# Performance work log

Hardware: AMD Instinct MI355X
Metric: run time of the kernel (lower is better)

The kernel has to match this reference:

```python
import math
import jax, jax.numpy as jnp
from jax import lax
import numpy as np

D_MODEL = 1024
BATCH = 8
SEQ = 2048
DEPTH = 2
DEC_BATCH = 128
DEC_SEQ = 8

GLA_HEADS = 4
GLA_DK = D_MODEL // 8
GLA_DV = D_MODEL // 4
GLA_GATE_RANK = 16
GLA_GATE_NORM = 16.0
GLA_CHUNK = 64
RWKV_HEAD = 64
RWKV_HEADS = D_MODEL // RWKV_HEAD
RWKV_WIDTH = RWKV_HEADS * RWKV_HEAD
RWKV_DECAY_LORA = 64
RWKV_A_LORA = 64
RWKV_G_LORA = 128
RWKV_GN_EPS = 64e-5
LRU_WIDTH = D_MODEL
LRU_BLOCKS = 8
LRU_BLOCK = LRU_WIDTH // LRU_BLOCKS
LRU_C = 8.0
CONV_W = 4
SSD_INNER = D_MODEL
SSD_HEADDIM = 64
SSD_HEADS = SSD_INNER // SSD_HEADDIM
SSD_GROUPS = 2
SSD_STATE = 128
SSD_CHUNK = 64
SSD_CONV_CH = SSD_INNER + 2 * SSD_GROUPS * SSD_STATE
D_FF = -(-8 * D_MODEL // (3 * 256)) * 256
NORM_EPS = 1e-6
GLA_COLS = 2 * GLA_HEADS * GLA_DK + 2 * GLA_HEADS * GLA_DV + GLA_GATE_RANK
RWKV_COLS = 3 * RWKV_WIDTH + RWKV_DECAY_LORA + RWKV_A_LORA + RWKV_G_LORA
IN0 = GLA_COLS + RWKV_COLS
MIX0 = GLA_HEADS * GLA_DV + RWKV_WIDTH
IN1 = 2 * LRU_WIDTH + SSD_INNER + SSD_CONV_CH + SSD_HEADS
MIX1 = LRU_WIDTH + SSD_INNER


def rmsnorm(x, g, eps=NORM_EPS):
    xf = x.astype(jnp.float32)
    y = xf * lax.rsqrt(jnp.mean(xf * xf, axis=-1, keepdims=True) + eps)
    return (y * g.astype(jnp.float32)).astype(x.dtype)


def split_cols(t, sizes):
    idx = np.cumsum(sizes)[:-1].tolist()
    return jnp.split(t, idx, axis=-1)


def pad_time(t, total):
    pad = total - t.shape[1]
    return jnp.pad(t, [(0, 0), (0, pad)] + [(0, 0)] * (t.ndim - 2))


def causal_dwconv(u, buf, w, b):
    t_len = u.shape[1]
    full = jnp.concatenate([buf.astype(u.dtype), u], axis=1)
    y = b
    for j in range(CONV_W):
        y = y + full[:, j:j + t_len] * w[j]
    return y, full[:, -(CONV_W - 1):]


def gla_chunked(q, k, v, log_a, s0):
    f32 = jnp.float32
    bsz, t_len, nh, _ = q.shape
    dv = v.shape[-1]
    c = min(GLA_CHUNK, t_len)
    n = -(-t_len // c)
    q, k, v, log_a = [pad_time(t.astype(f32), n * c).reshape(bsz, n, c, nh, t.shape[-1]) for t in (q, k, v, log_a)]
    b = jnp.cumsum(log_a, axis=2)
    b_last = b[:, :, -1]
    qd = q * jnp.exp(b)
    kd = k * jnp.exp(-b)
    mask = jnp.tril(jnp.ones((c, c), bool))
    scores = jnp.where(mask, jnp.einsum('bnihd,bnjhd->bnhij', qd, kd), 0.0)
    o_intra = jnp.einsum('bnhij,bnjhv->bnihv', scores, v)
    kc = k * jnp.exp(b_last[:, :, None] - b)
    d_state = jnp.einsum('bnjhd,bnjhv->bnhdv', kc, v)
    decay = jnp.exp(b_last)

    def step(s, inp):
        dec, ds = inp
        return s * dec[..., None] + ds, s

    s_fin, s_in = lax.scan(step, s0.astype(f32), (jnp.moveaxis(decay, 1, 0), jnp.moveaxis(d_state, 1, 0)))
    s_in = jnp.moveaxis(s_in, 0, 1)
    o = o_intra + jnp.einsum('bnihd,bnhdv->bnihv', qd, s_in)
    return o.reshape(bsz, n * c, nh, dv)[:, :t_len], s_fin


def rwkv7_scan(r, w, k, v, kk, a, s0):
    def step(s, inp):
        r_t, w_t, k_t, v_t, kk_t, a_t = inp
        sa = jnp.einsum('bhij,bhj->bhi', s, -kk_t)
        s = s * w_t[:, :, None, :] + sa[..., None] * (kk_t * a_t)[:, :, None, :] + v_t[..., None] * k_t[:, :, None, :]
        return s, jnp.einsum('bhij,bhj->bhi', s, r_t)

    xs = tuple(jnp.moveaxis(t, 1, 0) for t in (r, w, k, v, kk, a))
    s_fin, y = lax.scan(step, s0.astype(jnp.float32), xs)
    return jnp.moveaxis(y, 0, 1), s_fin


def ssd_chunked(x, dt, A, bm, cm, s0):
    f32 = jnp.float32
    bsz, t_len, nh, hp = x.shape
    ng, ns = bm.shape[2], bm.shape[3]
    hg = nh // ng
    c = min(SSD_CHUNK, t_len)
    n = -(-t_len // c)
    tot = n * c
    x = pad_time(x.astype(f32), tot).reshape(bsz, n, c, ng, hg, hp)
    dt = pad_time(dt.astype(f32), tot).reshape(bsz, n, c, ng, hg)
    bm = pad_time(bm.astype(f32), tot).reshape(bsz, n, c, ng, ns)
    cm = pad_time(cm.astype(f32), tot).reshape(bsz, n, c, ng, ns)
    cs = jnp.cumsum(dt * A.astype(f32).reshape(ng, hg), axis=2)
    seg = cs[:, :, :, None] - cs[:, :, None, :]
    mask = jnp.tril(jnp.ones((c, c), bool))[:, :, None, None]
    lmat = jnp.exp(jnp.where(mask, seg, -jnp.inf))
    xdt = x * dt[..., None]
    cb = jnp.einsum('bnigs,bnjgs->bngij', cm, bm)
    y_intra = jnp.einsum('bngij,bnijgh,bnjghp->bnighp', cb, lmat, xdt)
    cs_last = cs[:, :, -1]
    wts = jnp.exp(cs_last[:, :, None] - cs)
    d_state = jnp.einsum('bnjgs,bnjgh,bnjghp->bnghps', bm, wts, xdt)
    decay = jnp.exp(cs_last)

    def step(s, inp):
        dec, ds = inp
        return s * dec[..., None, None] + ds, s

    s_init = s0.astype(f32).reshape(bsz, ng, hg, hp, ns)
    s_fin, s_in = lax.scan(step, s_init, (jnp.moveaxis(decay, 1, 0), jnp.moveaxis(d_state, 1, 0)))
    s_in = jnp.moveaxis(s_in, 0, 1)
    y_inter = jnp.einsum('bnigs,bnigh,bnghps->bnighp', cm, jnp.exp(cs), s_in)
    y = (y_intra + y_inter).reshape(bsz, tot, nh, hp)[:, :t_len]
    return y, s_fin.reshape(bsz, nh, hp, ns)


def mix_ab(h, s_gla, s_rwkv, s_shift, w_in0, gla_w_a2, gla_b_a, gla_g_norm, rwkv_mu, rwkv_w0, rwkv_w2,
           rwkv_a0, rwkv_a2, rwkv_g2, rwkv_k_k, rwkv_k_a, rwkv_r_k, rwkv_ln_w, rwkv_ln_b, w_out0):
    f32 = jnp.float32
    bsz, t_len, _ = h.shape
    proj = h @ w_in0
    gla_cols, rwkv_cols = proj[..., :GLA_COLS], proj[..., GLA_COLS:]
    q, k, v, a_low, og = split_cols(gla_cols, [GLA_HEADS * GLA_DK, GLA_HEADS * GLA_DK, GLA_HEADS * GLA_DV,
                                              GLA_GATE_RANK, GLA_HEADS * GLA_DV])
    q = q.reshape(bsz, t_len, GLA_HEADS, GLA_DK) * (GLA_DK ** -0.5)
    k = k.reshape(bsz, t_len, GLA_HEADS, GLA_DK)
    v = v.reshape(bsz, t_len, GLA_HEADS, GLA_DV)
    log_a = jax.nn.log_sigmoid((a_low @ gla_w_a2 + gla_b_a).astype(f32)) / GLA_GATE_NORM
    log_a = log_a.reshape(bsz, t_len, GLA_HEADS, GLA_DK)
    o, s_gla_new = gla_chunked(q, k, v, log_a, s_gla)
    o = rmsnorm(o, gla_g_norm, 1e-5).reshape(bsz, t_len, GLA_HEADS * GLA_DV)
    o_gla = o * jax.nn.silu(og.astype(f32))
    prev = jnp.concatenate([s_shift[:, None].astype(rwkv_cols.dtype), rwkv_cols[:, :-1]], axis=1)
    mixed = rwkv_cols + (prev - rwkv_cols) * rwkv_mu
    r, kr, vr, w_low, a_lr, g_low = [t.astype(f32) for t in split_cols(
        mixed, [RWKV_WIDTH, RWKV_WIDTH, RWKV_WIDTH, RWKV_DECAY_LORA, RWKV_A_LORA, RWKV_G_LORA])]
    w = -jax.nn.softplus(-(rwkv_w0 + jnp.tanh(w_low) @ rwkv_w2)) - 0.5
    decay = jnp.exp(-jnp.exp(w))
    a = jax.nn.sigmoid(rwkv_a0 + a_lr @ rwkv_a2)
    g = jax.nn.sigmoid(g_low) @ rwkv_g2
    hd = lambda t: t.reshape(bsz, t_len, RWKV_HEADS, RWKV_HEAD)
    kk = hd(kr * rwkv_k_k)
    kk = kk / jnp.maximum(jnp.sqrt(jnp.sum(kk * kk, axis=-1, keepdims=True)), 1e-12)
    kr = kr * (1.0 + (a - 1.0) * rwkv_k_a)
    r_h, k_h, v_h = hd(r), hd(kr), hd(vr)
    y, s_rwkv_new = rwkv7_scan(r_h, hd(decay), k_h, v_h, kk, hd(a), s_rwkv)
    mu = jnp.mean(y, axis=-1, keepdims=True)
    var = jnp.mean(jnp.square(y - mu), axis=-1, keepdims=True)
    y = ((y - mu) * lax.rsqrt(var + RWKV_GN_EPS)).reshape(bsz, t_len, RWKV_WIDTH) * rwkv_ln_w + rwkv_ln_b
    bonus = jnp.sum(r_h * k_h * rwkv_r_k, axis=-1, keepdims=True) * v_h
    y_rwkv = (y + bonus.reshape(bsz, t_len, RWKV_WIDTH)) * g
    out = jnp.concatenate([o_gla, y_rwkv], axis=-1).astype(h.dtype) @ w_out0
    return out, s_gla_new, s_rwkv_new, rwkv_cols[:, -1]


def mix_cd(h, s_lru, s_lru_conv, s_ssd, s_ssd_conv, w_in1, lru_conv_w, lru_conv_b, lru_w_r, lru_b_r, lru_w_i,
           lru_b_i, lru_lambda, ssd_conv_w, ssd_conv_b, ssd_dt_bias, ssd_a_log, ssd_d, ssd_norm_w, w_out1):
    f32 = jnp.float32
    bsz, t_len, _ = h.shape
    proj = h @ w_in1
    gate_br, x_br, z, xbc, dt = split_cols(proj, [LRU_WIDTH, LRU_WIDTH, SSD_INNER, SSD_CONV_CH, SSD_HEADS])
    xc, lru_conv_new = causal_dwconv(x_br, s_lru_conv, lru_conv_w, lru_conv_b)
    xb = xc.astype(f32).reshape(bsz, t_len, LRU_BLOCKS, LRU_BLOCK)
    rg = jax.nn.sigmoid(jnp.einsum('btnd,nde->btne', xb, lru_w_r) + lru_b_r)
    ig = jax.nn.sigmoid(jnp.einsum('btnd,nde->btne', xb, lru_w_i) + lru_b_i)
    log_a = -LRU_C * rg * jax.nn.softplus(-lru_lambda.astype(f32).reshape(LRU_BLOCKS, LRU_BLOCK))
    a = jnp.exp(log_a).reshape(bsz, t_len, LRU_WIDTH)
    bterm = (jnp.sqrt(-jnp.expm1(2.0 * log_a)) * ig * xb).reshape(bsz, t_len, LRU_WIDTH)
    bterm = bterm.at[:, 0].add(a[:, 0] * s_lru.astype(f32))
    comb = lambda l, r: (l[0] * r[0], r[0] * l[1] + r[1])
    _, hseq = lax.associative_scan(comb, (a, bterm), axis=1)
    lru_out = hseq * jax.nn.gelu(gate_br.astype(f32))
    xbc_c, ssd_conv_new = causal_dwconv(xbc, s_ssd_conv, ssd_conv_w, ssd_conv_b)
    xbc_c = jax.nn.silu(xbc_c.astype(f32))
    xs, bm, cm = split_cols(xbc_c, [SSD_INNER, SSD_GROUPS * SSD_STATE, SSD_GROUPS * SSD_STATE])
# ... rest of the reference not shown
```

## Files before the change

### kernel.hip

```cpp
#include <hip/hip_runtime.h>
#include <hip/hip_cooperative_groups.h>
#include <cstdio>
namespace cg = cooperative_groups;

typedef unsigned short bf16_t;
typedef short bf16x8 __attribute__((ext_vector_type(8)));
typedef float f32x4 __attribute__((ext_vector_type(4)));

constexpr int DM = 1024;
constexpr int RP = 16384;
constexpr int MROWS = 17408;
constexpr int NSEQ = 136;
constexpr int LD0 = 6416, LD1 = 4624, DFF = 2816;
constexpr int C_Q = 0, C_K = 512, C_V = 1024, C_AL = 2048, C_OG = 2064;
constexpr int RW0 = 3088;
constexpr int C_R = RW0, C_KR = RW0 + 1024, C_VR = RW0 + 2048, C_LORA = RW0 + 3072;
constexpr int D_GATE = 0, D_XBR = 1024, D_Z = 2048, D_XBC = 3072, D_DT = 4608;

constexpr size_t O_Y = 0;
constexpr size_t O_PGLA = (size_t)MROWS * 1024;
constexpr size_t O_PRWKV = O_PGLA + 8ull * 4 * 128 * 256;
constexpr size_t O_PSHIFT = O_PRWKV + 8ull * 16 * 64 * 64;
constexpr size_t O_PLRU = O_PSHIFT + 8ull * 3328;
constexpr size_t O_PLRUC = O_PLRU + 8ull * 1024;
// ... 592 lines not shown
        for (int i = 0; i < 16; ++i) a += al[i] * wa2[i * 512 + k];
        const float la = -softplusf_(-a) * (1.f / 16.f);
        p->LA[(size_t)row * 512 + k] = f2bf(la);
      }
    }
  }
  for (int s = blockIdx.x; s < NSEQ; s += G) {
    const Seq q = get_seq(s);
    const bf16_t* pr = p->PROJ + (size_t)(q.row0 + q.T - 1) * LD0 + RW0;
    float* o = p->out + (q.sample ? O_SSHIFT + (size_t)q.b * 3328 : O_PSHIFT + (size_t)q.b * 3328);
    for (int j = tid; j < 3328; j += 256) o[j] = bf2f(pr[j]);
  }
}

#ifndef REP_SEL
#define REP_SEL -1
#endif
__device__ __forceinline__ int next_task(unsigned* ctr, char* smem, unsigned n) {
  int* st = (int*)(smem + 65024);
  __syncthreads();
  if (threadIdx.x == 0) *st = (int)atomicAdd(ctr, n);
  __syncthreads();
  return *st;
}

typedef float f32x2 __attribute__((ext_vector_type(2)));
__device__ __forceinline__ float dpp_f(float v, const int ctrl_sel) {
  int x = __float_as_int(v), r;
  if (ctrl_sel == 0) r = __builtin_amdgcn_update_dpp(0, x, 0xB1, 0xF, 0xF, true);
  else if (ctrl_sel == 1) r = __builtin_amdgcn_update_dpp(0, x, 0x4E, 0xF, 0xF, true);
  else if (ctrl_sel == 2) r = __builtin_amdgcn_update_dpp(0, x, 0x141, 0xF, 0xF, true);
  else r = __builtin_amdgcn_update_dpp(0, x, 0x140, 0xF, 0xF, true);
  return __int_as_float(r);
}
__device__ __forceinline__ float sum4(float v) { v += dpp_f(v, 0); v += dpp_f(v, 1); return v; }
__device__ __forceinline__ float sum8(float v) { v = sum4(v); v += dpp_f(v, 2); return v; }
__device__ __forceinline__ float wave_sum3(float v) {
  v = sum8(v); v += dpp_f(v, 3);
  const float a = __int_as_float(__builtin_amdgcn_readlane(__float_as_int(v), 0));
  const float b = __int_as_float(__builtin_amdgcn_readlane(__float_as_int(v), 16));
  const float c = __int_as_float(__builtin_amdgcn_readlane(__float_as_int(v), 32));
  const float d = __int_as_float(__builtin_amdgcn_readlane(__float_as_int(v), 48));
  return (a + b) + (c + d);
}
__device__ __forceinline__ float wave_sum2(float v) {
  v = sum8(v); v += dpp_f(v, 3);
  v += __shfl_xor(v, 16); v += __shfl_xor(v, 32);
  return v;
}

static __device__ __forceinline__ void gla_task(KP p, int s, int h, int cgp, char* smem) {
  float* sq = (float*)smem; float* sk = sq + 2048; float* sea = sk + 2048; float* sv = sea + 2048; float* so = sv + 512;
  const Seq q = get_seq(s);
  const int tid = threadIdx.x, c = tid >> 3, kg = tid & 7;
  const int stt = tid >> 4, skc = tid & 15;
  bf16_t* PROJ = p->PROJ; const bf16_t* LA = p->LA;
  const int nrep_ = q.T > 8 ? ((REP_SEL < 0 || REP_SEL == 0) ? p->rep_long : 1) : p->rep_short;
  for (int rep_ = 0; rep_ < nrep_; ++rep_) {
  const bool last_ = rep_ == nrep_ - 1;
  f32x2 S[8];
  if (q.sample) {
    const float* st = p->in[I_SGLA] + ((size_t)(q.b * 4 + h) * 128) * 256 + cgp * 32 + c;
#pragma unroll
    for (int i = 0; i < 8; ++i) { S[i].x = st[(size_t)(kg * 16 + 2 * i) * 256]; S[i].y = st[(size_t)(kg * 16 + 2 * i + 1) * 256]; }
  } else {
#pragma unroll
    for (int i = 0; i < 8; ++i) S[i] = (f32x2){0.f, 0.f};
  }
  const float qs = 0.08838834764831845f;
  uint4 uq = make_uint4(0, 0, 0, 0), uk = uq, ul = uq; unsigned uv = 0;
#define GLA_PREFETCH(T0)                                                                   \
  {                                                                                        \
    const int ns_ = min(16, q.T - (T0));                                                   \
    if (stt < ns_) {                                                                       \
      const size_t row_ = (size_t)(q.row0 + (T0) + stt);                                   \
      const bf16_t* pr_ = PROJ + row_ * LD0;                                               \
      uq = *(const uint4*)(pr_ + C_Q + h * 128 + skc * 8);                                 \
      uk = *(const uint4*)(pr_ + C_K + h * 128 + skc * 8);                                 \
      ul = *(const uint4*)(LA + row_ * 512 + h * 128 + skc * 8);                           \
      uv = *(const unsigned*)(pr_ + C_V + h * 256 + cgp * 32 + skc * 2);                   \
    }                                                                                      \
  }
  GLA_PREFETCH(0);
  for (int t0 = 0; t0 < q.T; t0 += 16) {
    const int ns = min(16, q.T - t0);
    __syncthreads();
    if (stt < ns) {
      f32x4* dq = (f32x4*)(sq + stt * 128 + skc * 8); f32x4* dk = (f32x4*)(sk + stt * 128 + skc * 8); f32x4* de = (f32x4*)(sea + stt * 128 + skc * 8);
      dq[0] = (f32x4){lo16(uq.x) * qs, hi16(uq.x) * qs, lo16(uq.y) * qs, hi16(uq.y) * qs};
      dq[1] = (f32x4){lo16(uq.z) * qs, hi16(uq.z) * qs, lo16(uq.w) * qs, hi16(uq.w) * qs};
      dk[0] = (f32x4){lo16(uk.x), hi16(uk.x), lo16(uk.y), hi16(uk.y)};
      dk[1] = (f32x4){lo16(uk.z), hi16(uk.z), lo16(uk.w), hi16(uk.w)};
      de[0] = (f32x4){__expf(lo16(ul.x)), __expf(hi16(ul.x)), __expf(lo16(ul.y)), __expf(hi16(ul.y))};
      de[1] = (f32x4){__expf(lo16(ul.z)), __expf(hi16(ul.z)), __expf(lo16(ul.w)), __expf(hi16(ul.w))};
      *(f32x2*)(sv + stt * 32 + skc * 2) = (f32x2){lo16(uv), hi16(uv)};
    }
    __syncthreads();
    if (t0 + 16 < q.T) GLA_PREFETCH(t0 + 16);
    struct GlaKE { float vv; f32x4 k[4], e[4]; };
    auto gla_loadke = [&](const int tt, GlaKE& o) {
      o.vv = sv[tt * 32 + c];
      const f32x4* k4 = (const f32x4*)(sk + tt * 128 + kg * 16);
      const f32x4* e4 = (const f32x4*)(sea + tt * 128 + kg * 16);
#pragma unroll
      for (int u = 0; u < 4; ++u) { o.k[u] = k4[u]; o.e[u] = e4[u]; }
    };
    auto gla_math = [&](const GlaKE& o, const int tt) -> float {
      const f32x4* q4 = (const f32x4*)(sq + tt * 128 + kg * 16);
      f32x4 qq[4];
#pragma unroll
      for (int u = 0; u < 4; ++u) qq[u] = q4[u];
      const f32x2 vv2 = (f32x2){o.vv, o.vv};
      f32x2 oa = (f32x2){0.f, 0.f}, ob = (f32x2){0.f, 0.f};
#pragma unroll
      for (int u = 0; u < 4; ++u) {
        S[2 * u] = o.e[u].xy * S[2 * u] + o.k[u].xy * vv2;         oa = qq[u].xy * S[2 * u] + oa;
        S[2 * u + 1] = o.e[u].zw * S[2 * u + 1] + o.k[u].zw * vv2; ob = qq[u].zw * S[2 * u + 1] + ob;
      }
      oa += ob;
      return sum8(oa.x + oa.y);
    };
    {
      GlaKE ga, gb;
      gla_loadke(0, ga);
#pragma unroll 1
      for (int tt = 0; tt < ns; tt += 2) {
        gla_loadke(tt + 1, gb);
        __builtin_amdgcn_sched_barrier(0);
        { const float o0 = gla_math(ga, tt); if (kg == 0) so[tt * 32 + c] = o0; }
        __builtin_amdgcn_sched_barrier(0);
        gla_loadke(min(tt + 2, ns - 1), ga);
        __builtin_amdgcn_sched_barrier(0);
        { const float o1 = gla_math(gb, tt + 1); if (kg == 0) so[(tt + 1) * 32 + c] = o1; }
        __builtin_amdgcn_sched_barrier(0);
      }
    }
    __syncthreads();
    if (stt < ns && last_) {
      const size_t row = (size_t)(q.row0 + t0 + stt);
      *(unsigned*)(PROJ + row * LD0 + C_V + h * 256 + cgp * 32 + skc * 2) = pack2(so[stt * 32 + skc * 2], so[stt * 32 + skc * 2 + 1]);
    }
  }
#undef GLA_PREFETCH
  float* dst = p->out + (q.sample ? O_SGLA : O_PGLA) + ((size_t)(q.b * 4 + h) * 128) * 256 + cgp * 32 + c;
  if (last_) {
#pragma unroll
  for (int i = 0; i < 8; ++i) { dst[(size_t)(kg * 16 + 2 * i) * 256] = S[i].x; dst[(size_t)(kg * 16 + 2 * i + 1) * 256] = S[i].y; }
  }
  }

}

static __device__ __forceinline__ void rwkv_task(KP p, int s, int h, char* smem) {
  float* sr = (float*)smem; float* sw = sr + 1024; float* skp = sw + 1024; float* snk = skp + 1024; float* sb = snk + 1024;
  float* sv = sb + 1024; float* sy = sv + 1024; float* sbon = sy + 1024; float* scar = sbon + 16;
  float* sg = scar + 384 + 512;
  float* spar = scar + 384;
  const Seq q = get_seq(s);
  const int tid = threadIdx.x, lane = tid & 63, wid = tid >> 6;
  const int i = tid >> 2, jg = tid & 3;
  bf16_t* PROJ = p->PROJ; const bf16_t* EW = p->EW; const bf16_t* AA = p->AA; const bf16_t* GG = p->GG;
  const int nrep_ = q.T > 8 ? ((REP_SEL < 0 || REP_SEL == 1) ? p->rep_long : 1) : p->rep_short;
  for (int rep_ = 0; rep_ < nrep_; ++rep_) {
  const bool last_ = rep_ == nrep_ - 1;
  f32x2 S[8];
  if (q.sample) {
    const f32x4* st = (const f32x4*)(p->in[I_SRWKV] + ((size_t)(q.b * 16 + h) * 64 + i) * 64 + jg * 16);
#pragma unroll
    for (int u = 0; u < 4; ++u) { f32x4 v = st[u]; S[2 * u] = v.xy; S[2 * u + 1] = v.zw; }
  } else {
#pragma unroll
    for (int u = 0; u < 8; ++u) S[u] = (f32x2){0.f, 0.f};
  }
  __syncthreads();
  if (tid < 192) {
    const int a = tid >> 6, j = tid & 63;
    scar[a * 64 + j] = q.sample ? p->in[I_SSHIFT][(size_t)q.b * 3328 + a * 1024 + h * 64 + j] : 0.f;
  }
  const int col = h * 64 + lane;
  if (tid < 64) {
    spar[lane] = p->in[I_MU][col]; spar[64 + lane] = p->in[I_MU][1024 + col]; spar[128 + lane] = p->in[I_MU][2048 + col];
    spar[192 + lane] = p->in[I_KK][col]; spar[256 + lane] = p->in[I_KA][col]; spar[320 + lane] = p->in[I_RK][col];
    spar[384 + lane] = p->in[I_LNW][col]; spar[448 + lane] = p->in[I_LNB][col];
  }
  unsigned xr[4], xk[4], xv[4], xe[4], xa[4], xg[4], yr = 0, yk = 0, yv = 0;
#pragma unroll
  for (int u = 0; u < 4; ++u) { xr[u] = xk[u] = xv[u] = xe[u] = xa[u] = xg[u] = 0; }
#define RWKV_PREFETCH(T0)                                                                  \
  {                                                                                        \
    const int ns_ = min(16, q.T - (T0));                                                   \
    _Pragma("unroll") for (int u = 0; u < 4; ++u) {                                        \
      const int tt_ = 4 * wid + u;                                                         \
      if (tt_ < ns_) {                                                                     \
        const size_t row_ = (size_t)(q.row0 + (T0) + tt_);                                 \
        const bf16_t* pr_ = PROJ + row_ * LD0;                                             \
        xr[u] = pr_[C_R + col]; xk[u] = pr_[C_KR + col]; xv[u] = pr_[C_VR + col];          \
        xe[u] = EW[row_ * 1024 + col]; xa[u] = AA[row_ * 1024 + col]; xg[u] = GG[row_ * 1024 + col]; \
      }                                                                                    \
    }                                                                                      \
    if (wid > 0 && 4 * wid < ns_) {                                                        \
      const bf16_t* pr_ = PROJ + (size_t)(q.row0 + (T0) + 4 * wid - 1) * LD0;              \
      yr = pr_[C_R + col]; yk = pr_[C_KR + col]; yv = pr_[C_VR + col];                     \
    }                                                                                      \
  }
  RWKV_PREFETCH(0);
  int par = 0;
  for (int t0 = 0; t0 < q.T; t0 += 16, par ^= 1) {
    const int ns = min(16, q.T - t0);
    __syncthreads();
    {
      const float mu_r = spar[lane], mu_k = spar[64 + lane], mu_v = spar[128 + lane];
      const float k_k = spar[192 + lane], k_a = spar[256 + lane], r_k = spar[320 + lane];
      float pr_r, pr_k, pr_v;
      if (wid > 0) { pr_r = bf2f(yr); pr_k = bf2f(yk); pr_v = bf2f(yv); }
      else { pr_r = scar[par * 192 + lane]; pr_k = scar[par * 192 + 64 + lane]; pr_v = scar[par * 192 + 128 + lane]; }
#pragma unroll
      for (int u = 0; u < 4; ++u) {
        const int tt = 4 * wid + u;
        const float cr = bf2f(xr[u]), ck = bf2f(xk[u]), cv = bf2f(xv[u]);
        if (tt < ns) {
          if (tt == ns - 1) { scar[(par ^ 1) * 192 + lane] = cr; scar[(par ^ 1) * 192 + 64 + lane] = ck; scar[(par ^ 1) * 192 + 128 + lane] = cv; }
          const float r = cr + (pr_r - cr) * mu_r, kr = ck + (pr_k - ck) * mu_k, vr = cv + (pr_v - cv) * mu_v;
          const float ew = bf2f(xe[u]);
          const float a = bf2f(xa[u]);
          const float w = __expf(-ew);
          const float kkr = kr * k_k;
          const float ss = wave_sum3(kkr * kkr);
          const float kk = kkr * rsqrtf(fmaxf(ss, 1e-24f));
          const float kp = kr * (1.f + (a - 1.f) * k_a);
          const float bon = wave_sum3(r * kp * r_k);
          sr[tt * 64 + lane] = r; sw[tt * 64 + lane] = w; skp[tt * 64 + lane] = kp; snk[tt * 64 + lane] = -kk;
          sb[tt * 64 + lane] = kk * a; sv[tt * 64 + lane] = vr; sg[tt * 64 + lane] = bf2f(xg[u]);
          if (lane == 0) sbon[tt] = bon;
        }
        pr_r = cr; pr_k = ck; pr_v = cv;
      }
    }
    __syncthreads();
    if (t0 + 16 < q.T) RWKV_PREFETCH(t0 + 16);
    struct RwN { float vi; f32x4 n[4]; };
    struct RwW { f32x4 w[4], b[4], k[4], r[4]; };
    auto rw_loadn = [&](const int tt, RwN& o) {
      o.vi = sv[tt * 64 + i];
      const f32x4* n4 = (const f32x4*)(snk + tt * 64 + jg * 16);
#pragma unroll
      for (int u = 0; u < 4; ++u) o.n[u] = n4[u];
    };
    auto rw_loadw = [&](const int tt, RwW& o) {
      const f32x4* w4 = (const f32x4*)(sw + tt * 64 + jg * 16);
      const f32x4* b4 = (const f32x4*)(sb + tt * 64 + jg * 16);
      const f32x4* k4 = (const f32x4*)(skp + tt * 64 + jg * 16);
      const f32x4* r4 = (const f32x4*)(sr + tt * 64 + jg * 16);
#pragma unroll
      for (int u = 0; u < 4; ++u) { o.w[u] = w4[u]; o.b[u] = b4[u]; o.k[u] = k4[u]; o.r[u] = r4[u]; }
    };
    auto rw_sa = [&](const RwN& o, const RwW& w) -> float {
      f32x2 saa = (f32x2){0.f, 0.f}, sab = (f32x2){0.f, 0.f};
#pragma unroll
      for (int u = 0; u < 4; ++u) { saa = S[2 * u] * o.n[u].xy + saa; sab = S[2 * u + 1] * o.n[u].zw + sab; }
      saa += sab;
      const float sa = sum4(saa.x + saa.y);
      const f32x2 viv = (f32x2){o.vi, o.vi};
#pragma unroll
      for (int u = 0; u < 4; ++u) {
        S[2 * u] = S[2 * u] * w.w[u].xy + viv * w.k[u].xy;
        S[2 * u + 1] = S[2 * u + 1] * w.w[u].zw + viv * w.k[u].zw;
      }
      return sa;
    };
    auto rw_upd = [&](const RwW& o, const float sa) -> float {
      const f32x2 sav = (f32x2){sa, sa};
      f32x2 ya = (f32x2){0.f, 0.f}, yb = (f32x2){0.f, 0.f}, yc = (f32x2){0.f, 0.f}, yd = (f32x2){0.f, 0.f};
#pragma unroll
      for (int u = 0; u < 4; u += 2) {
        S[2 * u] = sav * o.b[u].xy + S[2 * u];             ya = S[2 * u] * o.r[u].xy + ya;
        S[2 * u + 1] = sav * o.b[u].zw + S[2 * u + 1];     yb = S[2 * u + 1] * o.r[u].zw + yb;
        S[2 * u + 2] = sav * o.b[u + 1].xy + S[2 * u + 2]; yc = S[2 * u + 2] * o.r[u + 1].xy + yc;
        S[2 * u + 3] = sav * o.b[u + 1].zw + S[2 * u + 3]; yd = S[2 * u + 3] * o.r[u + 1].zw + yd;
      }
      ya += yb; yc += yd; ya += yc;
      return sum4(ya.x + ya.y);
    };
    {
      RwN na; RwW wv;
      rw_loadn(0, na);
#pragma unroll 1
      for (int tt = 0; tt < ns; ++tt) {
        rw_loadw(tt, wv);
        __builtin_amdgcn_sched_barrier(0);
        const float sa0 = rw_sa(na, wv);
        __builtin_amdgcn_sched_barrier(0);
        rw_loadn(min(tt + 1, ns - 1), na);
        __builtin_amdgcn_sched_barrier(0);
        const float y0 = rw_upd(wv, sa0);
        if (jg == 0) sy[tt * 64 + i] = y0;
        __builtin_amdgcn_sched_barrier(0);
      }
    }
    __syncthreads();
#pragma unroll
    for (int u = 0; u < 4; ++u) {
      const int tt = 4 * wid + u;
      if (tt < ns) {
        const size_t row = (size_t)(q.row0 + t0 + tt);
        const float y = sy[tt * 64 + lane];
        const float s1 = wave_sum3(y), s2 = wave_sum3(y * y);
        const float mean = s1 * (1.f / 64.f);
        const float var = fmaxf(s2 * (1.f / 64.f) - mean * mean, 0.f);
        const float gn = (y - mean) * rsqrtf(var + 64e-5f) * spar[384 + lane] + spar[448 + lane];
        const float o = (gn + sbon[tt] * sv[tt * 64 + lane]) * sg[tt * 64 + lane];
        if (last_) PROJ[row * LD0 + C_R + col] = f2bf(o);
      }
    }
  }
#undef RWKV_PREFETCH
  f32x4* dst = (f32x4*)(p->out + (q.sample ? O_SRWKV : O_PRWKV) + ((size_t)(q.b * 16 + h) * 64 + i) * 64 + jg * 16);
  if (last_) {
#pragma unroll
  for (int u = 0; u < 4; ++u) dst[u] = (f32x4){S[2 * u].x, S[2 * u].y, S[2 * u + 1].x, S[2 * u + 1].y};
  }
  }

}

__device__ void scan0_phase(KP p, char* smem) {
  const int NL = 384, NS = 2048 + 4096;
  const int G = (int)gridDim.x, b = (int)blockIdx.x;
  int next_long, long_stride;
  if (G >= 512) { next_long = b < 256 ? b : ((b >= 384 && b < 512) ? b - 128 : NL); long_stride = 1 << 20; }
  else { next_long = b; long_stride = G; }
  int cur = 0, batch_end = 0;
  for (;;) {
    int t;
    if (next_long < NL) { t = next_long; next_long += long_stride; }
    else {
      if (cur >= batch_end) {
        const int base = next_task(p->ctr + 0, smem, 8);
        if (base >= NS) break;
        cur = base; batch_end = min(base + 8, NS);
      }
      t = NL + cur++;
    }
    int is_rwkv, sq, hh, cg_ = 0;
    if (t < 128) { is_rwkv = 1; sq = t >> 4; hh = t & 15; }
    else if (t < 384) { t -= 128; is_rwkv = 0; sq = t >> 5; hh = (t >> 3) & 3; cg_ = t & 7; }
    else if (t < 384 + 2048) { t -= 384; is_rwkv = 1; sq = 8 + (t >> 4); hh = t & 15; }
    else { t -= 384 + 2048; is_rwkv = 0; sq = 8 + (t >> 5); hh = (t >> 3) & 3; cg_ = t & 7; }
    if (is_rwkv) rwkv_task(p, sq, hh, smem); else gla_task(p, sq, hh, cg_, smem);
  }
}

__device__ void gla_norm_phase(KP p) {
  const int lane = threadIdx.x & 63, wid = threadIdx.x >> 6;
  const int nw = gridDim.x * 4;
  const float* gn = p->in[I_GLA_GN];
  const float4 g4 = *(const float4*)(gn + lane * 4);
  for (int it = blockIdx.x * 4 + wid; it < MROWS * 4; it += nw) {
    const size_t row = it >> 2; const int h = it & 3;
    bf16_t* po = p->PROJ + row * LD0 + C_V + h * 256 + lane * 4;
    const uint2 uo = *(const uint2*)po;
    const uint2 ug = *(const uint2*)(p->PROJ + row * LD0 + C_OG + h * 256 + lane * 4);
    const float o0 = lo16(uo.x), o1 = hi16(uo.x), o2 = lo16(uo.y), o3 = hi16(uo.y);
    const float ss = wave_sum(o0 * o0 + o1 * o1 + o2 * o2 + o3 * o3);
    const float rs = rsqrtf(ss * (1.f / 256.f) + 1e-5f);
    uint2 r;
    r.x = pack2(o0 * rs * g4.x * siluf_(lo16(ug.x)), o1 * rs * g4.y * siluf_(hi16(ug.x)));
    r.y = pack2(o2 * rs * g4.z * siluf_(lo16(ug.y)), o3 * rs * g4.w * siluf_(hi16(ug.y)));
    *(uint2*)po = r;
  }
}

__device__ void prep1_phase(KP p) {
// ... 101 lines not shown
  const float Ah = -__expf(p->in[I_ALOG][h]);
  const float Dh = p->in[I_SD][h];
  uint4 ub0 = make_uint4(0, 0, 0, 0), uc0 = ub0, ub1 = ub0, uc1 = ub0; unsigned ux0 = 0, uz0 = 0, ux1 = 0, uz1 = 0; float udt0 = 0.f, udt1 = 0.f;
#define SSD_PF1(T0, R, UB, UC, UX, UZ, UDT)                                                \
    if ((R) < ns_) {                                                                       \
      const size_t row_ = (size_t)(q.row0 + (T0) + (R));                                   \
      const bf16_t* px_ = XBC + row_ * 1536;                                               \
      UB = *(const uint4*)(px_ + 1024 + g * 128 + skc * 8);                                \
      UC = *(const uint4*)(px_ + 1280 + g * 128 + skc * 8);                                \
      UX = *(const unsigned*)(px_ + h * 64 + pg * 32 + skc * 2);                           \
      UZ = *(const unsigned*)(PROJ + row_ * LD1 + D_Z + h * 64 + pg * 32 + skc * 2);       \
      UDT = DT[row_ * 16 + h];                                                             \
    }
#define SSD_PREFETCH(T0)                                                                   \
  { const int ns_ = min(32, q.T - (T0));                                                   \
    SSD_PF1(T0, stt, ub0, uc0, ux0, uz0, udt0) SSD_PF1(T0, stt + 16, ub1, uc1, ux1, uz1, udt1) }
#define SSD_ST1(R, UB, UC, UX, UDT)                                                        \
    if ((R) < ns) {                                                                        \
      f32x4* db = (f32x4*)(sB + (R) * 128 + skc * 8); f32x4* dc = (f32x4*)(sC + (R) * 128 + skc * 8); \
      db[0] = (f32x4){lo16(UB.x), hi16(UB.x), lo16(UB.y), hi16(UB.y)};                     \
      db[1] = (f32x4){lo16(UB.z), hi16(UB.z), lo16(UB.w), hi16(UB.w)};                     \
      dc[0] = (f32x4){lo16(UC.x), hi16(UC.x), lo16(UC.y), hi16(UC.y)};                     \
      dc[1] = (f32x4){lo16(UC.z), hi16(UC.z), lo16(UC.w), hi16(UC.w)};                     \
      *(f32x2*)(sx + (R) * 32 + skc * 2) = (f32x2){lo16(UX), hi16(UX)};                    \
      if (skc == 0) { sdt[(R)] = UDT; sda[(R)] = __expf(UDT * Ah); }                       \
    }
  SSD_PREFETCH(0);
  for (int t0 = 0; t0 < q.T; t0 += 32) {
    const int ns = min(32, q.T - t0);
    __syncthreads();
    const unsigned zc0 = uz0, zc1 = uz1;
    SSD_ST1(stt, ub0, uc0, ux0, udt0)
    SSD_ST1(stt + 16, ub1, uc1, ux1, udt1)
    __syncthreads();
    if (t0 + 32 < q.T) SSD_PREFETCH(t0 + 32);
    struct SsdOps { float xv, da, dt; f32x4 b[4], c[4]; };
    auto ssd_load = [&](const int tt, SsdOps& o) {
      o.xv = sx[tt * 32 + c]; o.da = sda[tt]; o.dt = sdt[tt];
      const f32x4* b4 = (const f32x4*)(sB + tt * 128 + ng * 16);
      const f32x4* c4 = (const f32x4*)(sC + tt * 128 + ng * 16);
#pragma unroll
      for (int u = 0; u < 4; ++u) { o.b[u] = b4[u]; o.c[u] = c4[u]; }
    };
    auto ssd_math = [&](const SsdOps& o) -> float {
      const float dx = o.dt * o.xv;
      const f32x2 da2 = (f32x2){o.da, o.da}, dx2 = (f32x2){dx, dx};
      f32x2 ya = (f32x2){0.f, 0.f}, yb = (f32x2){0.f, 0.f};
#pragma unroll
      for (int u = 0; u < 4; ++u) {
        S[2 * u] = da2 * S[2 * u] + dx2 * o.b[u].xy;         ya = o.c[u].xy * S[2 * u] + ya;
        S[2 * u + 1] = da2 * S[2 * u + 1] + dx2 * o.b[u].zw; yb = o.c[u].zw * S[2 * u + 1] + yb;
      }
      ya += yb;
      return sum8(ya.x + ya.y) + Dh * o.xv;
    };
    if (ns == 32) {
      SsdOps oa, ob;
      ssd_load(0, oa);
#pragma unroll
      for (int hh = 0; hh < 2; ++hh) {
        float yv[16];
#pragma unroll
        for (int tt = 0; tt < 16; tt += 2) {
          ssd_load(hh * 16 + tt + 1, ob);
          __builtin_amdgcn_sched_barrier(0);
          yv[tt] = ssd_math(oa);
          __builtin_amdgcn_sched_barrier(0);
          ssd_load(min(hh * 16 + tt + 2, 31), oa);
          __builtin_amdgcn_sched_barrier(0);
          yv[tt + 1] = ssd_math(ob);
          __builtin_amdgcn_sched_barrier(0);
        }
        if (ng == 0) {
#pragma unroll
          for (int tt = 0; tt < 16; ++tt) so[(hh * 16 + tt) * 32 + c] = yv[tt];
        }
      }
    } else {
      for (int tt = 0; tt < ns; ++tt) { SsdOps o; ssd_load(tt, o); const float y = ssd_math(o); if (ng == 0) so[tt * 32 + c] = y; }
    }
    __syncthreads();
    if (stt < ns) {
      const size_t row = (size_t)(q.row0 + t0 + stt);
      *(unsigned*)(PROJ + row * LD1 + D_Z + h * 64 + pg * 32 + skc * 2) =
          pack2(so[stt * 32 + skc * 2] * siluf_(lo16(zc0)), so[stt * 32 + skc * 2 + 1] * siluf_(hi16(zc0)));
    }
    if (stt + 16 < ns) {
      const size_t row = (size_t)(q.row0 + t0 + stt + 16);
      *(unsigned*)(PROJ + row * LD1 + D_Z + h * 64 + pg * 32 + skc * 2) =
          pack2(so[(stt + 16) * 32 + skc * 2] * siluf_(lo16(zc1)), so[(stt + 16) * 32 + skc * 2 + 1] * siluf_(hi16(zc1)));
    }
  }
#undef SSD_PREFETCH
#undef SSD_PF1
#undef SSD_ST1
  f32x4* dst = (f32x4*)(p->out + (q.sample ? O_SSSD : O_PSSD) + ((size_t)(q.b * 16 + h) * 64 + pg * 32 + c) * 128 + ng * 16);
#pragma unroll
  for (int u = 0; u < 4; ++u) dst[u] = (f32x4){S[2 * u].x, S[2 * u].y, S[2 * u + 1].x, S[2 * u + 1].y};
}

__device__ void scan1_phase(KP p, char* smem) {
  const int NL = 288, NS = 4096 + 512;
  const int G = (int)gridDim.x, b = (int)blockIdx.x;
  int next_long = b;
  int cur = 0, batch_end = 0;
  for (;;) {
    int t;
    if (next_long < NL) { t = next_long; next_long += G; }
    else {
      if (cur >= batch_end) {
        const int base = next_task(p->ctr + 1, smem, 8);
        if (base >= NS) break;
        cur = base; batch_end = min(base + 8, NS);
      }
      t = NL + cur++;
    }
    int is_lru, sq, a1, a2 = 0;
    if (t < 32) { is_lru = 1; sq = t >> 2; a1 = t & 3; }
    else if (t < 288) { t -= 32; is_lru = 0; sq = t >> 5; a1 = (t >> 1) & 15; a2 = t & 1; }
    else if (t < 288 + 4096) { t -= 288; is_lru = 0; sq = 8 + (t >> 5); a1 = (t >> 1) & 15; a2 = t & 1; }
    else { t -= 288 + 4096; is_lru = 1; sq = 8 + (t >> 2); a1 = t & 3; }
    if (is_lru) lru_task(p, sq, a1); else ssd_task(p, sq, a1, a2, smem);
  }
}

__device__ void ssd_norm_phase(KP p) {
  const int lane = threadIdx.x & 63, wid = threadIdx.x >> 6;
  const int nw = gridDim.x * 4;
  const float* nwt = p->in[I_SNW];
  for (int it = blockIdx.x * 4 + wid; it < MROWS * 2; it += nw) {
    const size_t row = it >> 1; const int g = it & 1;
    bf16_t* po = p->PROJ + row * LD1 + D_Z + g * 512 + lane * 8;
// ... 277 lines not shown
```

Baseline: 4.185 ms.

## Remap GLA/RWKV state tiles to two columns per thread and batch reductions

```diff
diff --git a/kernel.hip b/kernel.hip
--- a/kernel.hip
+++ b/kernel.hip
@@ -668,20 +668,23 @@
 static __device__ __forceinline__ void gla_task(KP p, int s, int h, int cgp, char* smem) {
   float* sq = (float*)smem; float* sk = sq + 2048; float* sea = sk + 2048; float* sv = sea + 2048; float* so = sv + 512;
   const Seq q = get_seq(s);
-  const int tid = threadIdx.x, c = tid >> 3, kg = tid & 7;
+  const int tid = threadIdx.x, cp = tid >> 4, k8 = tid & 15;
   const int stt = tid >> 4, skc = tid & 15;
   bf16_t* PROJ = p->PROJ; const bf16_t* LA = p->LA;
   const int nrep_ = q.T > 8 ? ((REP_SEL < 0 || REP_SEL == 0) ? p->rep_long : 1) : p->rep_short;
   for (int rep_ = 0; rep_ < nrep_; ++rep_) {
   const bool last_ = rep_ == nrep_ - 1;
-  f32x2 S[8];
+  f32x2 S0[4], S1[4];
   if (q.sample) {
-    const float* st = p->in[I_SGLA] + ((size_t)(q.b * 4 + h) * 128) * 256 + cgp * 32 + c;
-#pragma unroll
-    for (int i = 0; i < 8; ++i) { S[i].x = st[(size_t)(kg * 16 + 2 * i) * 256]; S[i].y = st[(size_t)(kg * 16 + 2 * i + 1) * 256]; }
+    const float* st = p->in[I_SGLA] + ((size_t)(q.b * 4 + h) * 128 + k8 * 8) * 256 + cgp * 32 + 2 * cp;
+#pragma unroll
+    for (int u = 0; u < 4; ++u) {
+      const f32x2 ra = *(const f32x2*)(st + (size_t)(2 * u) * 256), rb = *(const f32x2*)(st + (size_t)(2 * u + 1) * 256);
+      S0[u] = (f32x2){ra.x, rb.x}; S1[u] = (f32x2){ra.y, rb.y};
+    }
   } else {
 #pragma unroll
-    for (int i = 0; i < 8; ++i) S[i] = (f32x2){0.f, 0.f};
+    for (int u = 0; u < 4; ++u) { S0[u] = (f32x2){0.f, 0.f}; S1[u] = (f32x2){0.f, 0.f}; }
   }
   const float qs = 0.08838834764831845f;
   uint4 uq = make_uint4(0, 0, 0, 0), uk = uq, ul = uq; unsigned uv = 0;
@@ -713,41 +716,51 @@
     }
     __syncthreads();
     if (t0 + 16 < q.T) GLA_PREFETCH(t0 + 16);
-    struct GlaKE { float vv; f32x4 k[4], e[4]; };
-    auto gla_loadke = [&](const int tt, GlaKE& o) {
-      o.vv = sv[tt * 32 + c];
-      const f32x4* k4 = (const f32x4*)(sk + tt * 128 + kg * 16);
-      const f32x4* e4 = (const f32x4*)(sea + tt * 128 + kg * 16);
-#pragma unroll
-      for (int u = 0; u < 4; ++u) { o.k[u] = k4[u]; o.e[u] = e4[u]; }
+    struct GlaOps { f32x2 vv; f32x4 q[2], k[2], e[2]; };
+    auto gla_load = [&](const int tt, GlaOps& o) {
+      o.vv = *(const f32x2*)(sv + tt * 32 + 2 * cp);
+      const f32x4* q4 = (const f32x4*)(sq + tt * 128 + k8 * 8);
+      const f32x4* k4 = (const f32x4*)(sk + tt * 128 + k8 * 8);
+      const f32x4* e4 = (const f32x4*)(sea + tt * 128 + k8 * 8);
+      o.q[0] = q4[0]; o.q[1] = q4[1]; o.k[0] = k4[0]; o.k[1] = k4[1]; o.e[0] = e4[0]; o.e[1] = e4[1];
     };
-    auto gla_math = [&](const GlaKE& o, const int tt) -> float {
-      const f32x4* q4 = (const f32x4*)(sq + tt * 128 + kg * 16);
-      f32x4 qq[4];
-#pragma unroll
-      for (int u = 0; u < 4; ++u) qq[u] = q4[u];
-      const f32x2 vv2 = (f32x2){o.vv, o.vv};
-      f32x2 oa = (f32x2){0.f, 0.f}, ob = (f32x2){0.f, 0.f};
-#pragma unroll
-      for (int u = 0; u < 4; ++u) {
-        S[2 * u] = o.e[u].xy * S[2 * u] + o.k[u].xy * vv2;         oa = qq[u].xy * S[2 * u] + oa;
-        S[2 * u + 1] = o.e[u].zw * S[2 * u + 1] + o.k[u].zw * vv2; ob = qq[u].zw * S[2 * u + 1] + ob;
-      }
-      oa += ob;
-      return sum8(oa.x + oa.y);
+    auto gla_math = [&](const GlaOps& o, float& y0, float& y1) {
+      const f32x2 v0 = (f32x2){o.vv.x, o.vv.x}, v1 = (f32x2){o.vv.y, o.vv.y};
+      S0[0] = o.e[0].xy * S0[0] + o.k[0].xy * v0; S0[1] = o.e[0].zw * S0[1] + o.k[0].zw * v0;
+      S0[2] = o.e[1].xy * S0[2] + o.k[1].xy * v0; S0[3] = o.e[1].zw * S0[3] + o.k[1].zw * v0;
+      S1[0] = o.e[0].xy * S1[0] + o.k[0].xy * v1; S1[1] = o.e[0].zw * S1[1] + o.k[0].zw * v1;
+      S1[2] = o.e[1].xy * S1[2] + o.k[1].xy * v1; S1[3] = o.e[1].zw * S1[3] + o.k[1].zw * v1;
+      f32x2 a = o.q[0].xy * S0[0], b2 = o.q[0].zw * S0[1], c2 = o.q[0].xy * S1[0], d2 = o.q[0].zw * S1[1];
+      a = o.q[1].xy * S0[2] + a; b2 = o.q[1].zw * S0[3] + b2; c2 = o.q[1].xy * S1[2] + c2; d2 = o.q[1].zw * S1[3] + d2;
+      a += b2; c2 += d2;
+      y0 = a.x + a.y; y1 = c2.x + c2.y;
     };
     {
-      GlaKE ga, gb;
-      gla_loadke(0, ga);
+      GlaOps ga, gb;
+      gla_load(0, ga);
 #pragma unroll 1
-      for (int tt = 0; tt < ns; tt += 2) {
-        gla_loadke(tt + 1, gb);
-        __builtin_amdgcn_sched_barrier(0);
-        { const float o0 = gla_math(ga, tt); if (kg == 0) so[tt * 32 + c] = o0; }
-        __builtin_amdgcn_sched_barrier(0);
-        gla_loadke(min(tt + 2, ns - 1), ga);
-        __builtin_amdgcn_sched_barrier(0);
-        { const float o1 = gla_math(gb, tt + 1); if (kg == 0) so[(tt + 1) * 32 + c] = o1; }
+      for (int tt = 0; tt < ns; tt += 4) {
+        float yp0[4], yp1[4];
+#pragma unroll
+        for (int u = 0; u < 4; u += 2) {
+          gla_load(tt + u + 1, gb);
+          __builtin_amdgcn_sched_barrier(0);
+          gla_math(ga, yp0[u], yp1[u]);
+          __builtin_amdgcn_sched_barrier(0);
+          gla_load(min(tt + u + 2, ns - 1), ga);
+          __builtin_amdgcn_sched_barrier(0);
+          gla_math(gb, yp0[u + 1], yp1[u + 1]);
+          __builtin_amdgcn_sched_barrier(0);
+        }
+#pragma unroll
+        for (int u = 0; u < 4; ++u) {
+          yp0[u] = sum8(yp0[u]); yp0[u] += dpp_f(yp0[u], 3);
+          yp1[u] = sum8(yp1[u]); yp1[u] += dpp_f(yp1[u], 3);
+        }
+        if (k8 == 0) {
+#pragma unroll
+          for (int u = 0; u < 4; ++u) *(f32x2*)(so + (tt + u) * 32 + 2 * cp) = (f32x2){yp0[u], yp1[u]};
+        }
         __builtin_amdgcn_sched_barrier(0);
       }
     }
@@ -758,10 +771,13 @@
     }
   }
 #undef GLA_PREFETCH
-  float* dst = p->out + (q.sample ? O_SGLA : O_PGLA) + ((size_t)(q.b * 4 + h) * 128) * 256 + cgp * 32 + c;
+  float* dst = p->out + (q.sample ? O_SGLA : O_PGLA) + ((size_t)(q.b * 4 + h) * 128 + k8 * 8) * 256 + cgp * 32 + 2 * cp;
   if (last_) {
 #pragma unroll
-  for (int i = 0; i < 8; ++i) { dst[(size_t)(kg * 16 + 2 * i) * 256] = S[i].x; dst[(size_t)(kg * 16 + 2 * i + 1) * 256] = S[i].y; }
+    for (int u = 0; u < 4; ++u) {
+      *(f32x2*)(dst + (size_t)(2 * u) * 256) = (f32x2){S0[u].x, S1[u].x};
+      *(f32x2*)(dst + (size_t)(2 * u + 1) * 256) = (f32x2){S0[u].y, S1[u].y};
+    }
   }
   }
 
@@ -774,19 +790,19 @@
   float* spar = scar + 384;
   const Seq q = get_seq(s);
   const int tid = threadIdx.x, lane = tid & 63, wid = tid >> 6;
-  const int i = tid >> 2, jg = tid & 3;
+  const int rp = tid >> 3, j8 = tid & 7;
   bf16_t* PROJ = p->PROJ; const bf16_t* EW = p->EW; const bf16_t* AA = p->AA; const bf16_t* GG = p->GG;
   const int nrep_ = q.T > 8 ? ((REP_SEL < 0 || REP_SEL == 1) ? p->rep_long : 1) : p->rep_short;
   for (int rep_ = 0; rep_ < nrep_; ++rep_) {
   const bool last_ = rep_ == nrep_ - 1;
-  f32x2 S[8];
+  f32x2 S0[4], S1[4];
   if (q.sample) {
-    const f32x4* st = (const f32x4*)(p->in[I_SRWKV] + ((size_t)(q.b * 16 + h) * 64 + i) * 64 + jg * 16);
-#pragma unroll
-    for (int u = 0; u < 4; ++u) { f32x4 v = st[u]; S[2 * u] = v.xy; S[2 * u + 1] = v.zw; }
+    const f32x4* st0 = (const f32x4*)(p->in[I_SRWKV] + ((size_t)(q.b * 16 + h) * 64 + 2 * rp) * 64 + j8 * 8);
+    f32x4 v = st0[0]; S0[0] = v.xy; S0[1] = v.zw; v = st0[1]; S0[2] = v.xy; S0[3] = v.zw;
+    v = st0[16]; S1[0] = v.xy; S1[1] = v.zw; v = st0[17]; S1[2] = v.xy; S1[3] = v.zw;
   } else {
 #pragma unroll
-    for (int u = 0; u < 8; ++u) S[u] = (f32x2){0.f, 0.f};
+    for (int u = 0; u < 4; ++u) { S0[u] = (f32x2){0.f, 0.f}; S1[u] = (f32x2){0.f, 0.f}; }
   }
   __syncthreads();
   if (tid < 192) {
@@ -854,62 +870,65 @@
     }
     __syncthreads();
     if (t0 + 16 < q.T) RWKV_PREFETCH(t0 + 16);
-    struct RwN { float vi; f32x4 n[4]; };
-    struct RwW { f32x4 w[4], b[4], k[4], r[4]; };
+    struct RwN { f32x2 vi; f32x4 n[2]; };
+    struct RwW { f32x4 w[2], b[2], k[2], r[2]; };
     auto rw_loadn = [&](const int tt, RwN& o) {
-      o.vi = sv[tt * 64 + i];
-      const f32x4* n4 = (const f32x4*)(snk + tt * 64 + jg * 16);
-#pragma unroll
-      for (int u = 0; u < 4; ++u) o.n[u] = n4[u];
+      o.vi = *(const f32x2*)(sv + tt * 64 + 2 * rp);
+      const f32x4* n4 = (const f32x4*)(snk + tt * 64 + j8 * 8);
+      o.n[0] = n4[0]; o.n[1] = n4[1];
     };
     auto rw_loadw = [&](const int tt, RwW& o) {
-      const f32x4* w4 = (const f32x4*)(sw + tt * 64 + jg * 16);
-      const f32x4* b4 = (const f32x4*)(sb + tt * 64 + jg * 16);
-      const f32x4* k4 = (const f32x4*)(skp + tt * 64 + jg * 16);
-      const f32x4* r4 = (const f32x4*)(sr + tt * 64 + jg * 16);
-#pragma unroll
-      for (int u = 0; u < 4; ++u) { o.w[u] = w4[u]; o.b[u] = b4[u]; o.k[u] = k4[u]; o.r[u] = r4[u]; }
+      const f32x4* w4 = (const f32x4*)(sw + tt * 64 + j8 * 8);
+      const f32x4* b4 = (const f32x4*)(sb + tt * 64 + j8 * 8);
+      const f32x4* k4 = (const f32x4*)(skp + tt * 64 + j8 * 8);
+      const f32x4* r4 = (const f32x4*)(sr + tt * 64 + j8 * 8);
+      o.w[0] = w4[0]; o.w[1] = w4[1]; o.b[0] = b4[0]; o.b[1] = b4[1];
+      o.k[0] = k4[0]; o.k[1] = k4[1]; o.r[0] = r4[0]; o.r[1] = r4[1];
     };
-    auto rw_sa = [&](const RwN& o, const RwW& w) -> float {
-      f32x2 saa = (f32x2){0.f, 0.f}, sab = (f32x2){0.f, 0.f};
-#pragma unroll
-      for (int u = 0; u < 4; ++u) { saa = S[2 * u] * o.n[u].xy + saa; sab = S[2 * u + 1] * o.n[u].zw + sab; }
-      saa += sab;
-      const float sa = sum4(saa.x + saa.y);
-      const f32x2 viv = (f32x2){o.vi, o.vi};
-#pragma unroll
-      for (int u = 0; u < 4; ++u) {
-        S[2 * u] = S[2 * u] * w.w[u].xy + viv * w.k[u].xy;
-        S[2 * u + 1] = S[2 * u + 1] * w.w[u].zw + viv * w.k[u].zw;
-      }
-      return sa;
+    auto rw_sa = [&](const RwN& o, const RwW& w, float& sa0, float& sa1) {
+      f32x2 a0 = S0[0] * o.n[0].xy, a0b = S0[1] * o.n[0].zw, a1 = S1[0] * o.n[0].xy, a1b = S1[1] * o.n[0].zw;
+      a0 = S0[2] * o.n[1].xy + a0; a0b = S0[3] * o.n[1].zw + a0b; a1 = S1[2] * o.n[1].xy + a1; a1b = S1[3] * o.n[1].zw + a1b;
+      a0 += a0b; a1 += a1b;
+      sa0 = sum8(a0.x + a0.y); sa1 = sum8(a1.x + a1.y);
+      const f32x2 v0 = (f32x2){o.vi.x, o.vi.x}, v1 = (f32x2){o.vi.y, o.vi.y};
+      S0[0] = S0[0] * w.w[0].xy + v0 * w.k[0].xy; S0[1] = S0[1] * w.w[0].zw + v0 * w.k[0].zw;
+      S0[2] = S0[2] * w.w[1].xy + v0 * w.k[1].xy; S0[3] = S0[3] * w.w[1].zw + v0 * w.k[1].zw;
+      S1[0] = S1[0] * w.w[0].xy + v1 * w.k[0].xy; S1[1] = S1[1] * w.w[0].zw + v1 * w.k[0].zw;
+      S1[2] = S1[2] * w.w[1].xy + v1 * w.k[1].xy; S1[3] = S1[3] * w.w[1].zw + v1 * w.k[1].zw;
     };
-    auto rw_upd = [&](const RwW& o, const float sa) -> float {
-      const f32x2 sav = (f32x2){sa, sa};
-      f32x2 ya = (f32x2){0.f, 0.f}, yb = (f32x2){0.f, 0.f}, yc = (f32x2){0.f, 0.f}, yd = (f32x2){0.f, 0.f};
-#pragma unroll
-      for (int u = 0; u < 4; u += 2) {
-        S[2 * u] = sav * o.b[u].xy + S[2 * u];             ya = S[2 * u] * o.r[u].xy + ya;
-        S[2 * u + 1] = sav * o.b[u].zw + S[2 * u + 1];     yb = S[2 * u + 1] * o.r[u].zw + yb;
-        S[2 * u + 2] = sav * o.b[u + 1].xy + S[2 * u + 2]; yc = S[2 * u + 2] * o.r[u + 1].xy + yc;
-        S[2 * u + 3] = sav * o.b[u + 1].zw + S[2 * u + 3]; yd = S[2 * u + 3] * o.r[u + 1].zw + yd;
-      }
-      ya += yb; yc += yd; ya += yc;
-      return sum4(ya.x + ya.y);
+    auto rw_upd = [&](const RwW& o, const float sa0, const float sa1, float& y0, float& y1) {
+      const f32x2 s0 = (f32x2){sa0, sa0}, s1 = (f32x2){sa1, sa1};
+      S0[0] = s0 * o.b[0].xy + S0[0]; S0[1] = s0 * o.b[0].zw + S0[1]; S0[2] = s0 * o.b[1].xy + S0[2]; S0[3] = s0 * o.b[1].zw + S0[3];
+      S1[0] = s1 * o.b[0].xy + S1[0]; S1[1] = s1 * o.b[0].zw + S1[1]; S1[2] = s1 * o.b[1].xy + S1[2]; S1[3] = s1 * o.b[1].zw + S1[3];
+      f32x2 ya = S0[0] * o.r[0].xy, yb = S0[1] * o.r[0].zw, yc = S1[0] * o.r[0].xy, yd = S1[1] * o.r[0].zw;
+      ya = S0[2] * o.r[1].xy + ya; yb = S0[3] * o.r[1].zw + yb; yc = S1[2] * o.r[1].xy + yc; yd = S1[3] * o.r[1].zw + yd;
+      ya += yb; yc += yd;
+      y0 = ya.x + ya.y; y1 = yc.x + yc.y;
     };
     {
       RwN na; RwW wv;
       rw_loadn(0, na);
 #pragma unroll 1
-      for (int tt = 0; tt < ns; ++tt) {
-        rw_loadw(tt, wv);
-        __builtin_amdgcn_sched_barrier(0);
-        const float sa0 = rw_sa(na, wv);
-        __builtin_amdgcn_sched_barrier(0);
-        rw_loadn(min(tt + 1, ns - 1), na);
-        __builtin_amdgcn_sched_barrier(0);
-        const float y0 = rw_upd(wv, sa0);
-        if (jg == 0) sy[tt * 64 + i] = y0;
+      for (int tt = 0; tt < ns; tt += 4) {
+        float yp0[4], yp1[4];
+#pragma unroll
+        for (int u = 0; u < 4; ++u) {
+          rw_loadw(tt + u, wv);
+          __builtin_amdgcn_sched_barrier(0);
+          float sa0, sa1;
+          rw_sa(na, wv, sa0, sa1);
+          __builtin_amdgcn_sched_barrier(0);
+          rw_loadn(min(tt + u + 1, ns - 1), na);
+          __builtin_amdgcn_sched_barrier(0);
+          rw_upd(wv, sa0, sa1, yp0[u], yp1[u]);
+          __builtin_amdgcn_sched_barrier(0);
+        }
+#pragma unroll
+        for (int u = 0; u < 4; ++u) { yp0[u] = sum8(yp0[u]); yp1[u] = sum8(yp1[u]); }
+        if (j8 == 0) {
+#pragma unroll
+          for (int u = 0; u < 4; ++u) *(f32x2*)(sy + (tt + u) * 64 + 2 * rp) = (f32x2){yp0[u], yp1[u]};
+        }
         __builtin_amdgcn_sched_barrier(0);
       }
     }
@@ -930,10 +949,10 @@
     }
   }
 #undef RWKV_PREFETCH
-  f32x4* dst = (f32x4*)(p->out + (q.sample ? O_SRWKV : O_PRWKV) + ((size_t)(q.b * 16 + h) * 64 + i) * 64 + jg * 16);
+  f32x4* dst = (f32x4*)(p->out + (q.sample ? O_SRWKV : O_PRWKV) + ((size_t)(q.b * 16 + h) * 64 + 2 * rp) * 64 + j8 * 8);
   if (last_) {
-#pragma unroll
-  for (int u = 0; u < 4; ++u) dst[u] = (f32x4){S[2 * u].x, S[2 * u].y, S[2 * u + 1].x, S[2 * u + 1].y};
+    dst[0] = (f32x4){S0[0].x, S0[0].y, S0[1].x, S0[1].y}; dst[1] = (f32x4){S0[2].x, S0[2].y, S0[3].x, S0[3].y};
+    dst[16] = (f32x4){S1[0].x, S1[0].y, S1[1].x, S1[1].y}; dst[17] = (f32x4){S1[2].x, S1[2].y, S1[3].x, S1[3].y};
   }
   }
 
@@ -1141,7 +1160,7 @@
         S[2 * u + 1] = da2 * S[2 * u + 1] + dx2 * o.b[u].zw; yb = o.c[u].zw * S[2 * u + 1] + yb;
       }
       ya += yb;
-      return sum8(ya.x + ya.y) + Dh * o.xv;
+      return ya.x + ya.y + (ng == 0 ? Dh * o.xv : 0.f);
     };
     if (ns == 32) {
       SsdOps oa, ob;
@@ -1150,14 +1169,20 @@
       for (int hh = 0; hh < 2; ++hh) {
         float yv[16];
 #pragma unroll
-        for (int tt = 0; tt < 16; tt += 2) {
-          ssd_load(hh * 16 + tt + 1, ob);
-          __builtin_amdgcn_sched_barrier(0);
-          yv[tt] = ssd_math(oa);
-          __builtin_amdgcn_sched_barrier(0);
-          ssd_load(min(hh * 16 + tt + 2, 31), oa);
-          __builtin_amdgcn_sched_barrier(0);
-          yv[tt + 1] = ssd_math(ob);
+        for (int tt = 0; tt < 16; tt += 4) {
+#pragma unroll
+          for (int u = 0; u < 4; u += 2) {
+            ssd_load(hh * 16 + tt + u + 1, ob);
+            __builtin_amdgcn_sched_barrier(0);
+            yv[tt + u] = ssd_math(oa);
+            __builtin_amdgcn_sched_barrier(0);
+            ssd_load(min(hh * 16 + tt + u + 2, 31), oa);
+            __builtin_amdgcn_sched_barrier(0);
+            yv[tt + u + 1] = ssd_math(ob);
+            __builtin_amdgcn_sched_barrier(0);
+          }
+#pragma unroll
+          for (int u = 0; u < 4; ++u) yv[tt + u] = sum8(yv[tt + u]);
           __builtin_amdgcn_sched_barrier(0);
         }
         if (ng == 0) {
@@ -1166,7 +1191,7 @@
         }
       }
     } else {
-      for (int tt = 0; tt < ns; ++tt) { SsdOps o; ssd_load(tt, o); const float y = ssd_math(o); if (ng == 0) so[tt * 32 + c] = y; }
+      for (int tt = 0; tt < ns; ++tt) { SsdOps o; ssd_load(tt, o); const float y = sum8(ssd_math(o)); if (ng == 0) so[tt * 32 + c] = y; }
     }
     __syncthreads();
     if (stt < ns) {
```

After: 4.132 ms. About the same (-1.3%).
